# Kernel tuning notes

Measured on AMD Instinct MI355X. Metric: run time of the kernel, lower is better.

The kernel has to match this reference:

```python
"""Hybrid streaming-encoder layer: parallel gated branches (Griffin-style merge).

Inputs:  x   (BATCH, SEQ, D_MODEL) float32 residual stream
         mem (BATCH, MEM_LEN, D_MODEL) float32 fixed memory tokens
         per-layer parameters stacked on a leading DEPTH axis.
Output:  (BATCH, SEQ, D_MODEL) float32.

Per layer: h = RMSNorm(x); one combined input projection of h feeds three
branches -- forgetting attention (FoX), an S5 complex-diagonal state-space layer
(+GLU) and a 4-head cross-attention into mem. Each branch output is multiplied
by a SiLU gate of its own width, projected to D_MODEL, the three projections
are merged with per-channel sigmoid gates computed from h, followed by one
output projection and a residual add. A final RMSNorm closes the trunk.
"""
import math
import jax, jax.numpy as jnp
from jax import lax
import numpy as np

D_MODEL = 1024
BATCH = 4
SEQ = 8192
DEPTH = 1

MEM_LEN = 256
EPS = 1e-6
NEG = -1e30

FOX_HEAD_DIM = 64
D_FOX = 3 * D_MODEL // 4
FOX_HEADS = D_FOX // FOX_HEAD_DIM
Q_BLOCK = 128

D_S5 = 3 * D_MODEL // 4
S5_GROUP = 16
S5_GROUPS = D_S5 // S5_GROUP
S5_STATE = 64

D_MEM = D_MODEL // 2
MEM_HEADS = 4
MEM_HEAD_DIM = D_MEM // MEM_HEADS

N_BRANCH = 3
IN_SIZES = (D_FOX, D_FOX, D_FOX, FOX_HEADS, D_FOX,
            D_S5, D_S5,
            D_MEM, D_MEM,
            N_BRANCH * D_MODEL)
N_IN = sum(IN_SIZES)


def rms_norm(x, g):
    xf = x.astype(jnp.float32)
    y = xf * lax.rsqrt(jnp.mean(xf * xf, axis=-1, keepdims=True) + EPS)
    return (y * g.astype(jnp.float32)).astype(x.dtype)


def split_cols(z):
    offs = np.cumsum(np.array(IN_SIZES))[:-1].tolist()
    return jnp.split(z, offs, axis=-1)


def forgetting_attention(q, k, v, log_f):
    """q,k,v: (B,L,H,Dh); log_f: (B,L,H) float32 log forget gates.
    logit[t,s] = q_t.k_s/sqrt(Dh) + F_t - F_s for s<=t, F = cumsum(log_f)."""
    Bn, L, H, Dh = q.shape
    nb = L // Q_BLOCK
    F = jnp.cumsum(log_f, axis=1).transpose(0, 2, 1)
    kh = k.astype(jnp.float32).transpose(0, 2, 1, 3)
    vh = v.astype(jnp.float32).transpose(0, 2, 1, 3)
    qb = (q.astype(jnp.float32) * (Dh ** -0.5)).reshape(Bn, nb, Q_BLOCK, H, Dh).transpose(1, 0, 3, 2, 4)
    Fq = F.reshape(Bn, H, nb, Q_BLOCK).transpose(2, 0, 1, 3)
    starts = jnp.arange(nb, dtype=jnp.int32) * Q_BLOCK
    key_pos = jnp.arange(L, dtype=jnp.int32)

    def block(args):
        qi, Fi, s0 = args
        s = jnp.einsum('bhqd,bhkd->bhqk', qi, kh)
        s = s + Fi[..., None] - F[:, :, None, :]
        qpos = s0 + jnp.arange(Q_BLOCK, dtype=jnp.int32)
        s = jnp.where(key_pos[None, :] <= qpos[:, None], s, NEG)
        p = jax.nn.softmax(s, axis=-1)
        return jnp.einsum('bhqk,bhkd->bhqd', p, vh)

    out = lax.map(block, (qb, Fq, starts))
    return out.transpose(1, 0, 3, 2, 4).reshape(Bn, L, H * Dh).astype(q.dtype)


def s5_ssm(u, lam_re, lam_im, log_step, b_re, b_im, c_re, c_im, d_skip):
    """u: (B,L,D_S5). Groups of S5_GROUP channels drive a complex diagonal state
    of size S5_STATE (MIMO). ZOH discretisation; y = Re(C h) + D*u."""
    Bn, L, _ = u.shape
    f32 = jnp.float32
    uf = u.astype(f32).reshape(Bn, L, S5_GROUPS, S5_GROUP)
    step = jnp.exp(log_step.astype(f32))[:, None]
    lr, li = lam_re.astype(f32), lam_im.astype(f32)
    mag = jnp.exp(lr * step)
    ab_re, ab_im = mag * jnp.cos(li * step), mag * jnp.sin(li * step)
    den = lr * lr + li * li
    nr, ni = ab_re - 1.0, ab_im
    f_re = (nr * lr + ni * li) / den
    f_im = (ni * lr - nr * li) / den
    br, bi = b_re.astype(f32), b_im.astype(f32)
    bb_re = f_re[..., None] * br - f_im[..., None] * bi
    bb_im = f_re[..., None] * bi + f_im[..., None] * br
    x_re = jnp.einsum('gph,blgh->blgp', bb_re, uf)
    x_im = jnp.einsum('gph,blgh->blgp', bb_im, uf)
    a_re = jnp.broadcast_to(ab_re[None, None], (1, L, S5_GROUPS, S5_STATE))
    a_im = jnp.broadcast_to(ab_im[None, None], (1, L, S5_GROUPS, S5_STATE))

    def combine(e1, e2):
        a1r, a1i, b1r, b1i = e1
        a2r, a2i, b2r, b2i = e2
        return (a2r * a1r - a2i * a1i,
                a2r * a1i + a2i * a1r,
                a2r * b1r - a2i * b1i + b2r,
                a2r * b1i + a2i * b1r + b2i)

    _, _, h_re, h_im = lax.associative_scan(combine, (a_re, a_im, x_re, x_im), axis=1)
    y = (jnp.einsum('ghp,blgp->blgh', c_re.astype(f32), h_re)
         - jnp.einsum('ghp,blgp->blgh', c_im.astype(f32), h_im))
    y = y + d_skip.astype(f32).reshape(S5_GROUPS, S5_GROUP) * uf
    return y.reshape(Bn, L, D_S5).astype(u.dtype)


def memory_attention(q, mk, mv):
    """q: (B,L,Hm,Dm); mk,mv: (B,M,Hm,Dm)."""
    Bn, L = q.shape[:2]
    s = jnp.einsum('blhd,bmhd->bhlm', q.astype(jnp.float32), mk.astype(jnp.float32)) * (MEM_HEAD_DIM ** -0.5)
    p = jax.nn.softmax(s, axis=-1)
    o = jnp.einsum('bhlm,bmhd->blhd', p, mv.astype(jnp.float32))
    return o.reshape(Bn, L, D_MEM).astype(q.dtype)


def setup_inputs(seed: int = 0) -> dict:
    key = jax.random.key(seed)
    ks = jax.random.split(key, 24)
    f32 = jnp.float32
    nrm = lambda k, shape, scale: jax.random.normal(k, shape, f32) * scale
    x = nrm(ks[0], (BATCH, SEQ, D_MODEL), 1.0)
    mem = nrm(ks[1], (BATCH, MEM_LEN, D_MODEL), 1.0)
    g_norm = 1.0 + nrm(ks[2], (DEPTH, D_MODEL), 0.02)
    g_mem_norm = 1.0 + nrm(ks[3], (DEPTH, D_MODEL), 0.02)
    g_final = 1.0 + nrm(ks[4], (D_MODEL,), 0.02)
    w_in = nrm(ks[5], (DEPTH, D_MODEL, N_IN), D_MODEL ** -0.5)
    b_forget = jax.random.uniform(ks[6], (DEPTH, FOX_HEADS), f32, 1.0, 4.0)
    b_merge = nrm(ks[7], (DEPTH, N_BRANCH * D_MODEL), 0.01)
    w_mem_kv = nrm(ks[8], (DEPTH, D_MODEL, 2 * D_MEM), D_MODEL ** -0.5)
    lam_re = -0.5 + nrm(ks[9], (DEPTH, S5_GROUPS, S5_STATE), 0.01)
    lam_im = (math.pi * jnp.arange(S5_STATE, dtype=f32))[None, None, :] + nrm(ks[10], (DEPTH, S5_GROUPS, S5_STATE), 0.01)
    log_step = jax.random.uniform(ks[11], (DEPTH, S5_GROUPS), f32, math.log(1e-3), math.log(1e-1))
    s5_b_re = nrm(ks[12], (DEPTH, S5_GROUPS, S5_STATE, S5_GROUP), (2 * S5_GROUP) ** -0.5)
    s5_b_im = nrm(ks[13], (DEPTH, S5_GROUPS, S5_STATE, S5_GROUP), (2 * S5_GROUP) ** -0.5)
    s5_c_re = nrm(ks[14], (DEPTH, S5_GROUPS, S5_GROUP, S5_STATE), (2 * S5_STATE) ** -0.5)
    s5_c_im = nrm(ks[15], (DEPTH, S5_GROUPS, S5_GROUP, S5_STATE), (2 * S5_STATE) ** -0.5)
    s5_d = nrm(ks[16], (DEPTH, D_S5), 1.0)
    w_glu = nrm(ks[17], (DEPTH, D_S5, D_S5), D_S5 ** -0.5)
    b_glu = nrm(ks[18], (DEPTH, D_S5), 0.01)
    w_proj_fox = nrm(ks[19], (DEPTH, D_FOX, D_MODEL), D_FOX ** -0.5)
    w_proj_s5 = nrm(ks[20], (DEPTH, D_S5, D_MODEL), D_S5 ** -0.5)
    w_proj_mem = nrm(ks[21], (DEPTH, D_MEM, D_MODEL), D_MEM ** -0.5)
    w_out = nrm(ks[22], (DEPTH, D_MODEL, D_MODEL), D_MODEL ** -0.5)
    return {"x": x, "mem": mem, "g_norm": g_norm, "g_mem_norm": g_mem_norm, "g_final": g_final,
            "w_in": w_in, "b_forget": b_forget, "b_merge": b_merge, "w_mem_kv": w_mem_kv,
            "lam_re": lam_re, "lam_im": lam_im, "log_step": log_step,
            "s5_b_re": s5_b_re, "s5_b_im": s5_b_im, "s5_c_re": s5_c_re, "s5_c_im": s5_c_im,
            "s5_d": s5_d, "w_glu": w_glu, "b_glu": b_glu,
            "w_proj_fox": w_proj_fox, "w_proj_s5": w_proj_s5, "w_proj_mem": w_proj_mem, "w_out": w_out}


def reference(x, mem, g_norm, g_mem_norm, g_final, w_in, b_forget, b_merge, w_mem_kv,
              lam_re, lam_im, log_step, s5_b_re, s5_b_im, s5_c_re, s5_c_im, s5_d,
              w_glu, b_glu, w_proj_fox, w_proj_s5, w_proj_mem, w_out):
    Bn, L, _ = x.shape
    M = mem.shape[1]
    for l in range(DEPTH):
        h = rms_norm(x, g_norm[l])
        z = h @ w_in[l]
        q, k, v, fl, gf, u, gs, qm, gm, gl = split_cols(z)

        log_f = jax.nn.log_sigmoid(fl.astype(jnp.float32) + b_forget[l].astype(jnp.float32))
        y_fox = forgetting_attention(q.reshape(Bn, L, FOX_HEADS, FOX_HEAD_DIM),
                                     k.reshape(Bn, L, FOX_HEADS, FOX_HEAD_DIM),
                                     v.reshape(Bn, L, FOX_HEADS, FOX_HEAD_DIM), log_f)
        y_fox = y_fox * jax.nn.silu(gf)

        y_s5 = s5_ssm(u, lam_re[l], lam_im[l], log_step[l], s5_b_re[l], s5_b_im[l],
                      s5_c_re[l], s5_c_im[l], s5_d[l])
        y_s5 = jax.nn.gelu(y_s5)
        y_s5 = y_s5 * jax.nn.sigmoid(y_s5 @ w_glu[l] + b_glu[l])
        y_s5 = y_s5 * jax.nn.silu(gs)

        kv = rms_norm(mem, g_mem_norm[l]) @ w_mem_kv[l]
        mk, mv = jnp.split(kv, 2, axis=-1)
        y_mem = memory_attention(qm.reshape(Bn, L, MEM_HEADS, MEM_HEAD_DIM),
                                 mk.reshape(Bn, M, MEM_HEADS, MEM_HEAD_DIM),
                                 mv.reshape(Bn, M, MEM_HEADS, MEM_HEAD_DIM))
        y_mem = y_mem * jax.nn.silu(gm)

        gates = jax.nn.sigmoid(gl + b_merge[l]).reshape(Bn, L, N_BRANCH, D_MODEL)
        merged = (gates[:, :, 0] * (y_fox @ w_proj_fox[l])
                  + gates[:, :, 1] * (y_s5 @ w_proj_s5[l])
                  + gates[:, :, 2] * (y_mem @ w_proj_mem[l]))
        x = x + merged @ w_out[l]
    return rms_norm(x, g_final)
```

## Files before the change

kernel.hip:

```cpp
#include <hip/hip_runtime.h>
#include <hip/hip_cooperative_groups.h>
#include <stdint.h>
#include <stdio.h>
namespace cg = cooperative_groups;

#ifndef COOP
#define COOP 1
#define XCD_MODE 0
#endif

#define DI __device__ __forceinline__
#ifdef ONLY_PHASE
#define PH(n) ((n) == ONLY_PHASE && p.phase_lo <= (n) && (n) <= p.phase_hi)
#else
#define PH(n) (p.phase_lo <= (n) && (n) <= p.phase_hi)
#endif
#define SYNC_BEFORE(n)                                        \
  if (p.phase_lo < (n) && (n) <= p.phase_hi) {                \
    xcd_barrier(xb);                                          \
  }
typedef unsigned short u16;
using bf16x8 = __attribute__((ext_vector_type(8))) short;
using f32x4 = __attribute__((ext_vector_type(4))) float;
using u32x4 = __attribute__((ext_vector_type(4))) unsigned;
using u32x2 = __attribute__((ext_vector_type(2))) unsigned;

constexpr int T_ = 32768, L_ = 8192;
constexpr int LDS_BYTES = 73728;
constexpr int NPHASE = 9;

constexpr size_t MiB = 1u << 20;
constexpr float LOG2E = 1.4426950408889634f;
constexpr float QSCALE = 0.125f * LOG2E;
constexpr int KLD = 1088;
constexpr size_t OFF_H = 0;
constexpr size_t OFF_Q = 68 * MiB;
constexpr size_t OFF_GF = 116 * MiB;
constexpr size_t OFF_U = 164 * MiB;
constexpr size_t OFF_GS = 212 * MiB;
constexpr size_t OFF_YS5A = 260 * MiB;
constexpr size_t OFF_QM = 308 * MiB;
constexpr size_t OFF_GM = 340 * MiB;
constexpr size_t OFF_MERGED = 372 * MiB;
constexpr size_t OFF_WINT = 440 * MiB;
constexpr size_t OFF_WGLT = 453 * MiB;
constexpr size_t OFF_WKVT = 460 * MiB;
constexpr size_t OFF_WOUTT = 463 * MiB;
constexpr size_t OFF_WPFT = 466 * MiB;
constexpr size_t OFF_WPST = 468 * MiB;
constexpr size_t OFF_WPMT = 470 * MiB;
constexpr size_t OFF_WGLUT = 471 * MiB;
constexpr size_t OFF_MEMN = 473 * MiB;
constexpr size_t OFF_MK = 476 * MiB;
constexpr size_t OFF_MVT = 477 * MiB;
constexpr size_t OFF_LOGF = 478 * MiB;
constexpr size_t OFF_F = 480 * MiB;
constexpr size_t OFF_S5AB = 482 * MiB;
constexpr size_t OFF_S5BB = 483 * MiB;
constexpr size_t OFF_S5S = 484 * MiB;
constexpr size_t OFF_PART = 496 * MiB;
constexpr size_t OFF_GATE = OFF_GS;
constexpr size_t OFF_CTL = 498 * MiB;
constexpr size_t WS_END = 499 * MiB;

struct Params {
  const float *x, *mem, *g_norm, *g_mem_norm, *g_final, *w_in, *b_forget, *b_merge, *w_mem_kv;
  const float *lam_re, *lam_im, *log_step, *b_re, *b_im, *c_re, *c_im, *s5_d, *w_glu, *b_glu;
  const float *w_pf, *w_ps, *w_pm, *w_out;
  float* out;
  char* ws;
  int phase_lo, phase_hi;
};

DI unsigned pack2(float a, float b) {
  unsigned r;
  asm volatile("v_cvt_pk_bf16_f32 %0, %1, %2" : "=v"(r) : "v"(a), "v"(b));
  return r;
}
DI u32x4 pack8_mfma(float a0, float a1, float a2, float a3, float a4, float a5, float a6, float a7) {
  u32x4 r;
  asm volatile("v_cvt_pk_bf16_f32 %0, %4, %5\n\tv_cvt_pk_bf16_f32 %1, %6, %7\n\tv_cvt_pk_bf16_f32 %2, %8, %9\n\tv_cvt_pk_bf16_f32 %3, %10, %11\n\ts_nop 1"
               : "=&v"(r[0]), "=&v"(r[1]), "=&v"(r[2]), "=&v"(r[3])
               : "v"(a0), "v"(a1), "v"(a2), "v"(a3), "v"(a4), "v"(a5), "v"(a6), "v"(a7));
  return r;
}
DI u16 f2bf(float x) { return (u16)(pack2(x, x) & 0xffffu); }
DI float bflo(unsigned v) { return __uint_as_float(v << 16); }
DI float bfhi(unsigned v) { return __uint_as_float(v & 0xffff0000u); }
DI float sigmoidf_(float x) { return 1.f / (1.f + __expf(-x)); }
DI float siluf_(float x) { return x / (1.f + __expf(-x)); }
DI float gelu_tanh(float x) {
  float z = 0.7978845608028654f * (x + 0.044715f * x * x * x);
  float e = __expf(2.f * z);
  float th = 1.f - 2.f / (e + 1.f);
  return 0.5f * x * (1.f + th);
}
DI float wave_sum(float v) {
#pragma unroll
  for (int o = 32; o > 0; o >>= 1) v += __shfl_xor(v, o);
  return v;
}
DI f32x4 mfma16(bf16x8 a, bf16x8 b, f32x4 c) { return __builtin_amdgcn_mfma_f32_16x16x32_bf16(a, b, c, 0, 0, 0); }

template <bool SWAP, int DEPTH = 1, bool LEAN = false>
DI void gemm_core(f32x4 (&acc)[4][4], const u16* __restrict__ A, int lda, const u16* __restrict__ Bt, int ldb, int K, char* smem) {
  const int tid = threadIdx.x, lane = tid & 63, w = tid >> 6, wr = w >> 1, wc = w & 1, l15 = lane & 15, g = lane >> 4;
  const int lrow = tid >> 3, lch = tid & 7;
  const char* ap = (const char*)A;
  const char* bp = (const char*)Bt;
  const unsigned aoff = (unsigned)(lrow * lda + lch * 8) * 2u;
  const unsigned boff = (unsigned)(lrow * ldb + lch * 8) * 2u;
  u32x4 ra0[4], rb0[4], ra1[4], rb1[4];
  const int nk = K >> 6;
#define G_LOAD(RA, RB, KT)                                                        \
  _Pragma("unroll") for (int c = 0; c < 4; ++c) {                                 \
    RA[c] = *(const u32x4*)(ap + ((size_t)c * 64 * lda + (KT) * 128) + aoff);     \
    RB[c] = *(const u32x4*)(bp + ((size_t)c * 64 * ldb + (KT) * 128) + boff);     \
  }
#define G_STORE(RA, RB, BO)                                                       \
  _Pragma("unroll") for (int c = 0; c < 4; ++c) {                                 \
    *(u32x4*)(wbase + (BO) + c * 32 * 128) = RA[c];                               \
    *(u32x4*)(wbase + (BO) + 16384 + c * 32 * 128) = RB[c];                       \
  }
#define G_COMPUTE_FULL(BO)                                                             \
  {                                                                               \
    bf16x8 af[2][4], bfr[2][4];                                                   \
    _Pragma("unroll") for (int i = 0; i < 4; ++i) af[0][i] = *(const bf16x8*)(ard0 + (BO) + i * 16 * 128);  \
    _Pragma("unroll") for (int j = 0; j < 4; ++j) bfr[0][j] = *(const bf16x8*)(brd0 + (BO) + j * 16 * 128); \
    _Pragma("unroll") for (int i = 0; i < 4; ++i) af[1][i] = *(const bf16x8*)(ard1 + (BO) + i * 16 * 128);  \
    _Pragma("unroll") for (int j = 0; j < 4; ++j) bfr[1][j] = *(const bf16x8*)(brd1 + (BO) + j * 16 * 128); \
    __builtin_amdgcn_sched_barrier(0);                                            \
    __builtin_amdgcn_s_setprio(1);                                                \
    _Pragma("unroll") for (int s = 0; s < 2; ++s)                                 \
      _Pragma("unroll") for (int i = 0; i < 4; ++i)                               \
        _Pragma("unroll") for (int j = 0; j < 4; ++j)                             \
          acc[i][j] = SWAP ? mfma16(bfr[s][j], af[s][i], acc[i][j]) : mfma16(af[s][i], bfr[s][j], acc[i][j]); \
    __builtin_amdgcn_s_setprio(0);                                                \
  }
#define G_COMPUTE_LEAN(BO)                                                        \
  _Pragma("unroll") for (int s = 0; s < 2; ++s) {                                 \
    bf16x8 af[4];                                                                 \
    _Pragma("unroll") for (int i = 0; i < 4; ++i) af[i] = *(const bf16x8*)((s ? ard1 : ard0) + (BO) + i * 16 * 128);  \
    _Pragma("unroll") for (int j = 0; j < 4; ++j) {                               \
      const bf16x8 bfr = *(const bf16x8*)((s ? brd1 : brd0) + (BO) + j * 16 * 128);   \
      _Pragma("unroll") for (int i = 0; i < 4; ++i)                               \
        acc[i][j] = SWAP ? mfma16(bfr, af[i], acc[i][j]) : mfma16(af[i], bfr, acc[i][j]); \
    }                                                                             \
  }
#define G_COMPUTE(BO) if constexpr (LEAN) { G_COMPUTE_LEAN(BO) } else { G_COMPUTE_FULL(BO) }
  char* wbase = smem + lrow * 128 + ((lch ^ ((lrow >> 1) & 7)) << 4);
  const int hsw = l15 >> 1;
  const char* ard0 = smem + (wr * 64 + l15) * 128 + ((g ^ hsw) << 4);
  const char* ard1 = smem + (wr * 64 + l15) * 128 + (((4 + g) ^ hsw) << 4);
  const char* brd0 = smem + 16384 + (wc * 64 + l15) * 128 + ((g ^ hsw) << 4);
  const char* brd1 = smem + 16384 + (wc * 64 + l15) * 128 + (((4 + g) ^ hsw) << 4);
  if constexpr (DEPTH == 2) {
    G_LOAD(ra0, rb0, 0);
    G_LOAD(ra1, rb1, 1);
    G_STORE(ra0, rb0, 0);
    __syncthreads();
    for (int kt = 0; kt < nk; kt += 2) {
      if (kt + 2 < nk) G_LOAD(ra0, rb0, kt + 2);
      __builtin_amdgcn_sched_barrier(0);
      G_COMPUTE(0);
      __builtin_amdgcn_sched_barrier(0);
      G_STORE(ra1, rb1, 32768);
      __syncthreads();
      if (kt + 3 < nk) G_LOAD(ra1, rb1, kt + 3);
      __builtin_amdgcn_sched_barrier(0);
      G_COMPUTE(32768);
      __builtin_amdgcn_sched_barrier(0);
      if (kt + 2 < nk) G_STORE(ra0, rb0, 0);
      __syncthreads();
    }
  } else if constexpr (LEAN) {
#define G_LOADH(P, OFF, LD, KT)                                                   \
  _Pragma("unroll") for (int c = 0; c < 4; ++c) ra0[c] = *(const u32x4*)((P) + ((size_t)c * 64 * (LD) + (KT) * 128) + (OFF));
#define G_STOREH(BO)                                                              \
  _Pragma("unroll") for (int c = 0; c < 4; ++c) *(u32x4*)(wbase + (BO) + c * 32 * 128) = ra0[c];
#define G_COMPUTE_S(BO, S)                                                        \
  {                                                                               \
    bf16x8 af[4];                                                                 \
    _Pragma("unroll") for (int i = 0; i < 4; ++i) af[i] = *(const bf16x8*)((S ? ard1 : ard0) + (BO) + i * 16 * 128);  \
    _Pragma("unroll") for (int j = 0; j < 4; ++j) {                               \
      const bf16x8 bfr = *(const bf16x8*)((S ? brd1 : brd0) + (BO) + j * 16 * 128);   \
      _Pragma("unroll") for (int i = 0; i < 4; ++i)                               \
        acc[i][j] = SWAP ? mfma16(bfr, af[i], acc[i][j]) : mfma16(af[i], bfr, acc[i][j]); \
    }                                                                             \
  }
#define G_HALF(CUR, NXT, KTN)                                                     \
  {                                                                               \
    const int ktn_ = (KTN) < nk ? (KTN) : nk - 1;                                 \
    G_LOADH(ap, aoff, lda, ktn_)                                                  \
    __builtin_amdgcn_sched_barrier(0);                                            \
    G_COMPUTE_S(CUR, 0)                                                           \
    __builtin_amdgcn_sched_barrier(0);                                            \
    G_STOREH(NXT)                                                                 \
    G_LOADH(bp, boff, ldb, ktn_)                                                  \
    __builtin_amdgcn_sched_barrier(0);                                            \
    G_COMPUTE_S(CUR, 1)                                                           \
    __builtin_amdgcn_sched_barrier(0);                                            \
    G_STOREH((NXT) + 16384)                                                       \
    __syncthreads();                                                              \
  }
    G_LOADH(ap, aoff, lda, 0)
    G_STOREH(0)
    G_LOADH(bp, boff, ldb, 0)
    G_STOREH(16384)
    __syncthreads();
    for (int kt = 0; kt < nk; kt += 2) {
      G_HALF(0, 32768, kt + 1)
      G_HALF(32768, 0, kt + 2)
    }
#undef G_LOADH
#undef G_STOREH
#undef G_COMPUTE_S
#undef G_HALF
  } else {
    const int grow = w * 8 + (lane >> 3);
    const int glc = (lane & 7) ^ ((w * 4 + (lane >> 4)) & 7);
    const unsigned gaoff = (unsigned)(grow * lda + glc * 8) * 2u;
    const unsigned gboff = (unsigned)(grow * ldb + glc * 8) * 2u;
    char* gl = smem + w * 1024 + lane * 16;
#define G_GLDS(KT, BO)                                                            \
  _Pragma("unroll") for (int c = 0; c < 4; ++c) {                                 \
    __builtin_amdgcn_global_load_lds((const unsigned*)(ap + ((size_t)c * 64 * lda + (size_t)(KT) * 128) + gaoff),          \
                                     (unsigned*)(gl + (BO) + c * 4096), 16, 0, 0);                                          \
    __builtin_amdgcn_global_load_lds((const unsigned*)(bp + ((size_t)c * 64 * ldb + (size_t)(KT) * 128) + gboff),          \
                                     (unsigned*)(gl + (BO) + 16384 + c * 4096), 16, 0, 0);                                  \
  }
    G_GLDS(0, 0)
    __syncthreads();
    for (int kt = 0; kt < nk; kt += 2) {
      G_GLDS(kt + 1, 32768)
      __builtin_amdgcn_sched_barrier(0);
      G_COMPUTE(0);
      __syncthreads();
      { const int k2 = (kt + 2 < nk) ? kt + 2 : nk - 1; G_GLDS(k2, 0) }
      __builtin_amdgcn_sched_barrier(0);
      G_COMPUTE(32768);
      __syncthreads();
    }
#undef G_GLDS
  }
#undef G_LOAD
#undef G_STORE
#undef G_COMPUTE
#undef G_COMPUTE_FULL
#undef G_COMPUTE_LEAN
}

DI void zero_acc(f32x4 (&acc)[4][4]) {
#pragma unroll
  for (int i = 0; i < 4; ++i)
#pragma unroll
    for (int j = 0; j < 4; ++j) acc[i][j] = f32x4{0.f, 0.f, 0.f, 0.f};
}

DI void swz(int v, int NT, int GN, int& mt, int& nt) {
#if XCD_MODE == 0
  int xcd = v & 7, j = v >> 3;
#else
  int xcd = (v & 511) >> 6, j = ((v >> 9) << 6) + (v & 63);
#endif
  int per_mg = 8 * NT;
  int mg = j / per_mg, r = j - mg * per_mg;
  int ng = r / (8 * GN), wv = r - ng * (8 * GN);
  mt = xcd * 32 + mg * 8 + (wv & 7);
  nt = ng * GN + (wv >> 3);
}

DI void epi_rowmajor(const f32x4 (&acc)[4][4], u16* dst, int ld, int m0, int c0, int mode, char* smem) {
  const int tid = threadIdx.x, lane = tid & 63, w = tid >> 6, wr = w >> 1, wc = w & 1, l15 = lane & 15, g = lane >> 4;
#pragma unroll
  for (int i = 0; i < 4; ++i) {
    const int row = wr * 64 + i * 16 + l15;
#pragma unroll
    for (int j = 0; j < 4; ++j) {
      f32x4 v = acc[i][j];
      if (mode == 1) { v[0] *= QSCALE; v[1] *= QSCALE; v[2] *= QSCALE; v[3] *= QSCALE; }
      else if (mode == 2) { v[0] = siluf_(v[0]); v[1] = siluf_(v[1]); v[2] = siluf_(v[2]); v[3] = siluf_(v[3]); }
      u32x2 o = {pack2(v[0], v[1]), pack2(v[2], v[3])};
      *(u32x2*)(smem + row * 272 + (wc * 64 + j * 16 + g * 4) * 2) = o;
    }
  }
  __syncthreads();
#pragma unroll
  for (int c = 0; c < 8; ++c) {
    const int id = c * 256 + tid, row = id >> 4, ch = id & 15;
    const u32x4 v = *(const u32x4*)(smem + row * 272 + ch * 16);
    *(u32x4*)(dst + (size_t)(m0 + row) * ld + c0 + ch * 8) = v;
  }
  __syncthreads();
}
DI void epi_rowmajor_direct(const f32x4 (&acc)[4][4], u16* dst, int ld, int m0, int c0, int mode) {
  const int tid = threadIdx.x, lane = tid & 63, w = tid >> 6, wr = w >> 1, wc = w & 1, l15 = lane & 15, g = lane >> 4;
#pragma unroll
  for (int i = 0; i < 4; ++i) {
    const size_t row = (size_t)(m0 + wr * 64 + i * 16 + l15);
#pragma unroll
    for (int j = 0; j < 4; ++j) {
      f32x4 v = acc[i][j];
      if (mode == 1) { v[0] *= QSCALE; v[1] *= QSCALE; v[2] *= QSCALE; v[3] *= QSCALE; }
      else if (mode == 2) { v[0] = siluf_(v[0]); v[1] = siluf_(v[1]); v[2] = siluf_(v[2]); v[3] = siluf_(v[3]); }
      u32x2 o = {pack2(v[0], v[1]), pack2(v[2], v[3])};
      *(u32x2*)(dst + row * ld + c0 + wc * 64 + j * 16 + g * 4) = o;
    }
  }
}
DI void epi_transposed(const f32x4 (&acc)[4][4], u16* dst, int m0, int c0, int H, int lgDh, int lgLk) {
  const int tid = threadIdx.x, lane = tid & 63, w = tid >> 6, wr = w >> 1, wc = w & 1, l15 = lane & 15, g = lane >> 4;
#pragma unroll
  for (int i = 0; i < 4; ++i) {
    const int token = m0 + wr * 64 + i * 16 + g * 4;
    const int bidx = token >> lgLk, tl = token & ((1 << lgLk) - 1);
#pragma unroll
    for (int j = 0; j < 4; ++j) {
      const int col = c0 + wc * 64 + j * 16 + l15;
      const int head = col >> lgDh, d = col & ((1 << lgDh) - 1);
      f32x4 v = acc[i][j];
      u32x2 o = {pack2(v[0], v[1]), pack2(v[2], v[3])};
      *(u32x2*)(dst + ((((((size_t)bidx * H + head) << lgDh) + d) << lgLk) + tl)) = o;
    }
  }
}

template <int D, bool FOX, bool PF, int NQ>
DI void attn_item(const u16* __restrict__ qbase, int ldq, const u16* __restrict__ kbase, int ldk,
                  const u16* __restrict__ vtbase, int ldv, const float* __restrict__ Fseq, int q0, int nkv,
                  const u16* __restrict__ gate, u16* outp, float scale, float kmaxv, char* smem) {
  const int tid = threadIdx.x, lane = tid & 63, w = tid >> 6, l15 = lane & 15, g = lane >> 4;
  constexpr int KROW = D * 2 + 16;
  constexpr int KBYTES = 64 * KROW;
  constexpr int VBYTES = D * 144;
  constexpr int BUF = KBYTES + VBYTES + 256;
  constexpr int NL = D / 32;
  constexpr int KCH = D / 8;
  static_assert(2 * BUF <= LDS_BYTES, "attn lds");

  bf16x8 qf[NQ][D / 32];
#pragma unroll
  for (int qi = 0; qi < NQ; ++qi)
#pragma unroll
    for (int s = 0; s < D / 32; ++s)
      qf[qi][s] = *(const bf16x8*)(qbase + (size_t)(w * (16 * NQ) + qi * 16 + l15) * ldq + s * 32 + g * 8);
  float fq[NQ];
#pragma unroll
  for (int qi = 0; qi < NQ; ++qi) fq[qi] = FOX ? Fseq[q0 + w * (16 * NQ) + qi * 16 + l15] : 0.f;
  f32x4 ot[D / 16][NQ];
#pragma unroll
  for (int dt = 0; dt < D / 16; ++dt)
#pragma unroll
    for (int qi = 0; qi < NQ; ++qi) ot[dt][qi] = f32x4{0, 0, 0, 0};
  float mrun[NQ], lsum[NQ];
#pragma unroll
  for (int qi = 0; qi < NQ; ++qi) { mrun[qi] = -1e30f; lsum[qi] = 0.f; }
  float qk[NQ];
#pragma unroll
  for (int qi = 0; qi < NQ; ++qi) {
    float ss = 0.f;
    if (FOX) {
#pragma unroll
      for (int s = 0; s < D / 32; ++s)
#pragma unroll
        for (int e = 0; e < 8; ++e) {
          const float v = __uint_as_float(((unsigned)(unsigned short)qf[qi][s][e]) << 16);
          ss += v * v;
        }
      ss += __shfl_xor(ss, 16);
      ss += __shfl_xor(ss, 32);
    }
    qk[qi] = sqrtf(ss) * kmaxv * 1.002f + 1e-3f;
  }
  int* flags = (int*)(smem + 73664);

  u32x4 kr[NL], vr[NL];
  f32x4 fr = {0, 0, 0, 0};
#define krow(c) (((c) * 256 + tid) / KCH)
#define kch(c) (((c) * 256 + tid) % KCH)
#define vrow(c) (((c) * 256 + tid) >> 3)
#define vch(c) (tid & 7)
#define ATT_LOAD(J)                                                                                   \
  {                                                                                                   \
    const int s0_ = (J) * 64;                                                                         \
    _Pragma("unroll") for (int c = 0; c < NL; ++c) {                                                  \
      kr[c] = *(const u32x4*)(kbase + (size_t)(s0_ + krow(c)) * ldk + kch(c) * 8);                    \
      vr[c] = *(const u32x4*)(vtbase + (size_t)vrow(c) * ldv + s0_ + vch(c) * 8);                     \
    }                                                                                                 \
    if (FOX && tid < 16) fr = *(const f32x4*)(Fseq + s0_ + tid * 4);                                  \
  }
#define ATT_STORE(BO)                                                                                 \
// ... 328 lines not shown
  u16* WoutT = (u16*)(ws + OFF_WOUTT);
  u16* WpfT = (u16*)(ws + OFF_WPFT);
  u16* WpsT = (u16*)(ws + OFF_WPST);
  u16* WpmT = (u16*)(ws + OFF_WPMT);
  u16* WgluT = (u16*)(ws + OFF_WGLUT);
  u16* memn = (u16*)(ws + OFF_MEMN);
  u16* mkbuf = (u16*)(ws + OFF_MK);
  u16* mvT = (u16*)(ws + OFF_MVT);
  float* logf = (float*)(ws + OFF_LOGF);
  float* Fbuf = (float*)(ws + OFF_F);
  float2* abar = (float2*)(ws + OFF_S5AB);
  float* bbar = (float*)(ws + OFF_S5BB);
  float2* Sst = (float2*)(ws + OFF_S5S);
  float* part = (float*)(ws + OFF_PART);
  unsigned* ctl = (unsigned*)(ws + OFF_CTL);
  u16* kbuf = (u16*)p.out;
  u16* vT = (u16*)((char*)p.out + 48 * MiB);

  {
    if (PH(0)) {
      TIDVARS
      if (bid == 0 && tid < 128) ctl[tid] = 0u;
      float* tile = (float*)smem;
      for (int ti = bid; ti < 3344; ti += nblk) {
        const float* src; int ld, col0, K; u16* dst; int tt;
        if (ti < 576) { src = p.w_in; ld = 8716; col0 = 0; K = 1024; dst = WinT; tt = ti; }
        else if (ti < 1408) { src = p.w_in; ld = 8716; col0 = 2316; K = 1024; dst = WinT + (size_t)2304 * KLD; tt = ti - 576; }
        else if (ti < 2176) { src = p.w_in; ld = 8716; col0 = 5644; K = 1024; dst = WglT; tt = ti - 1408; }
        else if (ti < 2432) { src = p.w_mem_kv; ld = 1024; col0 = 0; K = 1024; dst = WkvT; tt = ti - 2176; }
        else if (ti < 2688) { src = p.w_out; ld = 1024; col0 = 0; K = 1024; dst = WoutT; tt = ti - 2432; }
        else if (ti < 2880) { src = p.w_pf; ld = 1024; col0 = 0; K = 768; dst = WpfT; tt = ti - 2688; }
        else if (ti < 3072) { src = p.w_ps; ld = 1024; col0 = 0; K = 768; dst = WpsT; tt = ti - 2880; }
        else if (ti < 3200) { src = p.w_pm; ld = 1024; col0 = 0; K = 512; dst = WpmT; tt = ti - 3072; }
        else { src = p.w_glu; ld = 768; col0 = 0; K = 768; dst = WgluT; tt = ti - 3200; }
        const int nkt = K >> 6;
        const int dld = (K == 1024) ? KLD : K;
        const int k0 = (tt % nkt) * 64, n0 = (tt / nkt) * 64;
#pragma unroll 4
        for (int i = 0; i < 16; ++i) {
          int k = i * 4 + w, n = lane;
          tile[k * 65 + n] = src[(size_t)(k0 + k) * ld + col0 + n0 + n];
        }
        __syncthreads();
#pragma unroll 4
        for (int i = 0; i < 16; ++i) {
          int n = i * 4 + w, k = lane;
          dst[(size_t)(n0 + n) * dld + k0 + k] = f2bf(tile[k * 65 + n]);
        }
        __syncthreads();
      }
      float* wfl = (float*)smem;
      for (int idx = tid; idx < 12288; idx += 256) {
        int k = idx / 12, j = idx - k * 12;
        wfl[j * 1024 + k] = p.w_in[(size_t)k * 8716 + 2304 + j];
      }
      __syncthreads();
      for (int row = bid * 4 + w; row < T_ + 1024; row += nblk * 4) {
        const bool isx = row < T_;
        const float* src = isx ? p.x + (size_t)row * 1024 : p.mem + (size_t)(row - T_) * 1024;
        const float* gsrc = isx ? p.g_norm : p.g_mem_norm;
        u16* dst = isx ? hbuf + (size_t)row * KLD : memn + (size_t)(row - T_) * KLD;
        float4 xv[4];
        float ss = 0.f;
#pragma unroll
        for (int i = 0; i < 4; ++i) {
          xv[i] = *(const float4*)(src + i * 256 + lane * 4);
          ss += xv[i].x * xv[i].x + xv[i].y * xv[i].y + xv[i].z * xv[i].z + xv[i].w * xv[i].w;
        }
        ss = wave_sum(ss);
        const float rstd = rsqrtf(ss * (1.f / 1024.f) + 1e-6f);
#pragma unroll
        for (int i = 0; i < 4; ++i) {
          float4 gv = *(const float4*)(gsrc + i * 256 + lane * 4);
          xv[i].x *= rstd * gv.x; xv[i].y *= rstd * gv.y; xv[i].z *= rstd * gv.z; xv[i].w *= rstd * gv.w;
          u32x2 o = {pack2(xv[i].x, xv[i].y), pack2(xv[i].z, xv[i].w)};
          *(u32x2*)(dst + i * 256 + lane * 4) = o;
        }
        if (isx) {
          float myfl = 0.f;
#pragma unroll
          for (int j = 0; j < 12; ++j) {
            float a = 0.f;
#pragma unroll
            for (int i = 0; i < 4; ++i) {
              float4 wv = *(const float4*)(wfl + j * 1024 + i * 256 + lane * 4);
              a += xv[i].x * wv.x + xv[i].y * wv.y + xv[i].z * wv.z + xv[i].w * wv.w;
            }
            a = wave_sum(a);
            if (lane == j) myfl = a;
          }
          if (lane < 12) {
            float xx = myfl + p.b_forget[lane];
            float lf = fminf(xx, 0.f) - log1pf(__expf(-fabsf(xx)));
            const int b = row >> 13, t = row & (L_ - 1);
            logf[(size_t)(b * 12 + lane) * L_ + t] = lf;
          }
        }
      }
      {
        const int gid = bid * 256 + tid;
        if (gid < 3072) {
          const int g = gid >> 6;
          const float step = expf(p.log_step[g]);
          const float lr = p.lam_re[gid], li = p.lam_im[gid];
          const float mag = expf(lr * step);
          const float ar = mag * cosf(li * step), ai = mag * sinf(li * step);
          const float den = lr * lr + li * li;
          const float nr = ar - 1.f, ni = ai;
          const float fr = (nr * lr + ni * li) / den, fi = (ni * lr - nr * li) / den;
          abar[gid] = make_float2(ar, ai);
#pragma unroll
          for (int h = 0; h < 16; ++h) {
            const float br = p.b_re[(size_t)gid * 16 + h], bi = p.b_im[(size_t)gid * 16 + h];
            bbar[(size_t)gid * 32 + h] = fr * br - fi * bi;
            bbar[(size_t)gid * 32 + 16 + h] = fr * bi + fi * br;
          }
        }
      }
      __syncthreads();
    }
    SYNC_BEFORE(1);
    if (PH(1)) {
      TIDVARS
      float* sm = (float*)smem;
      for (int seq = bid; seq < 48; seq += nblk) {
        const float* src = logf + (size_t)seq * L_ + tid * 32;
        float* dst = Fbuf + (size_t)seq * L_ + tid * 32;
        float v[32];
#pragma unroll
        for (int i = 0; i < 8; ++i) {
          float4 t = *(const float4*)(src + i * 4);
          v[4 * i] = t.x; v[4 * i + 1] = t.y; v[4 * i + 2] = t.z; v[4 * i + 3] = t.w;
        }
        float run = 0.f;
#pragma unroll
        for (int i = 0; i < 32; ++i) { run += v[i]; v[i] = run; }
        float incl = run;
#pragma unroll
        for (int o = 1; o < 64; o <<= 1) {
          float t = __shfl_up(incl, o);
          if (lane >= o) incl += t;
        }
        if (lane == 63) sm[w] = incl;
        __syncthreads();
        float base = incl - run;
        for (int w2 = 0; w2 < w; ++w2) base += sm[w2];
#pragma unroll
        for (int i = 0; i < 8; ++i) {
          float4 t = make_float4((v[4 * i] + base) * LOG2E, (v[4 * i + 1] + base) * LOG2E, (v[4 * i + 2] + base) * LOG2E, (v[4 * i + 3] + base) * LOG2E);
          *(float4*)(dst + i * 4) = t;
        }
        __syncthreads();
      }
      for (int pn = 0;; ++pn) {
        int v;
        if (nblk == 512) {
          const int i_ = bid >> 3, x_ = bid & 7;
          int j_;
          if (pn < 20) j_ = 64 * pn + i_;
          else if (i_ < 32 && pn < 24) j_ = 1280 + 32 * (pn - 20) + i_;
          else if (i_ < 8 && pn == 24) j_ = 1408 + i_;
          else break;
          v = j_ * 8 + x_;
        } else {
          v = bid + pn * nblk;
          if (v >= 11264 + 64) break;
        }
        const u16 *A, *Bt;
        int m0, n0;
        bool kvtile = v >= 11264;
        if (!kvtile) {
          int mt, nt;
          swz(v, 44, 4, mt, nt);
          m0 = mt * 128; n0 = nt * 128;
          A = hbuf + (size_t)m0 * KLD; Bt = WinT + (size_t)n0 * KLD;
        } else {
          int kv = v - 11264;
          m0 = (kv >> 3) * 128; n0 = (kv & 7) * 128;
          A = memn + (size_t)m0 * KLD; Bt = WkvT + (size_t)n0 * KLD;
        }
        const bool transp = kvtile ? (n0 >= 512) : (n0 >= 1536 && n0 < 2304);
        f32x4 acc[4][4];
        zero_acc(acc);
        if (transp) {
          gemm_core<false, 1>(acc, A, KLD, Bt, KLD, 1024, smem);
          if (kvtile) epi_transposed(acc, mvT, m0, n0 - 512, 4, 7, 8);
          else epi_transposed(acc, vT, m0, n0 - 1536, 12, 6, 13);
        } else {
          gemm_core<true>(acc, A, KLD, Bt, KLD, 1024, smem);
          u16* dst; int ld, c0, mode;
          if (kvtile) { dst = mkbuf; ld = 512; c0 = n0; mode = 0; }
          else if (n0 < 768) { dst = qbuf; ld = 768; c0 = n0; mode = 1; }
          else if (n0 < 1536) { dst = kbuf; ld = 768; c0 = n0 - 768; mode = 0; }
          else if (n0 < 3072) { dst = gfbuf; ld = 768; c0 = n0 - 2304; mode = 2; }
          else if (n0 < 3840) { dst = ubuf; ld = 768; c0 = n0 - 3072; mode = 0; }
          else if (n0 < 4608) { dst = gsbuf; ld = 768; c0 = n0 - 3840; mode = 2; }
          else if (n0 < 5120) { dst = qmbuf; ld = 512; c0 = n0 - 4608; mode = 0; }
          else { dst = gmbuf; ld = 512; c0 = n0 - 5120; mode = 2; }
          epi_rowmajor(acc, dst, ld, m0, c0, mode, smem);
          if (!kvtile && n0 >= 768 && n0 < 1536) {
            float mxv = 0.f;
#pragma unroll
            for (int i = 0; i < 4; ++i) {
              float ss = 0.f;
#pragma unroll
              for (int j = 0; j < 4; ++j)
#pragma unroll
                for (int r = 0; r < 4; ++r) {
                  const float v = __uint_as_float(((unsigned)f2bf(acc[i][j][r])) << 16);
                  ss += v * v;
                }
              ss += __shfl_xor(ss, 16);
              ss += __shfl_xor(ss, 32);
              mxv = fmaxf(mxv, ss);
            }
#pragma unroll
            for (int o = 1; o < 16; o <<= 1) mxv = fmaxf(mxv, __shfl_xor(mxv, o));
            if (lane == 0) atomicMax(&ctl[(m0 >> 13) * 12 + ((n0 - 768) >> 6) + (w & 1)], __float_as_uint(mxv));
          }
        }
      }
    }
    SYNC_BEFORE(2);
    if (PH(2)) {
      TIDVARS
      int* qslot = (int*)(smem + 73696);
#define NEXT_ITEM(CTR)                                        \
      {                                                       \
        if (tid == 0) *qslot = (int)atomicAdd(&ctl[CTR], 1u); \
        __syncthreads();                                      \
        it = *qslot;                                          \
        __syncthreads();                                      \
      }
      int it;
      for (;;) {
        NEXT_ITEM(64);
        if (it >= 3072) break;
        {
#ifndef NO_FOX
          const int qt = 63 - it / 48, bh = it % 48, b = bh / 12, h = bh % 12;
          const int q0 = qt * 128;
          const size_t qoff = ((size_t)(b * L_ + q0)) * 768 + h * 64;
          attn_item<64, true, true, 2>(qbuf + qoff, 768, kbuf + (size_t)b * L_ * 768 + h * 64, 768,
                              vT + (size_t)(b * 12 + h) * 64 * L_, L_, Fbuf + (size_t)(b * 12 + h) * L_, q0, 2 * qt + 2,
                              gfbuf + qoff, qbuf + qoff, 1.f, sqrtf(__uint_as_float(ctl[b * 12 + h])), smem);
#endif
        }
      }
      for (;;) {
        NEXT_ITEM(65);
        if (it >= 2048) break;
        {
#ifndef NO_MEM
          const int im = it;
          const int hm = im & 3, qt = (im >> 2) & 127, b = im >> 9;
          const int q0 = qt * 64;
          const size_t qoff = ((size_t)(b * L_ + q0)) * 512 + hm * 128;
          attn_item<128, false, false, 1>(qmbuf + qoff, 512, mkbuf + (size_t)b * 256 * 512 + hm * 128, 512,
                                mvT + (size_t)(b * 4 + hm) * 128 * 256, 256, nullptr, q0, 4,
                                gmbuf + qoff, qmbuf + qoff, 0.08838834764831845f * LOG2E, 0.f, smem);
#endif
        }
      }
      for (;;) {
        NEXT_ITEM(66);
        if (it >= 1536) break;
        {
#ifndef NO_S5P1
          const int wi = it * 4 + w;
          const int g = wi % 48, cg = (wi / 48) & 31, b = wi / (48 * 32);
          char* xs = smem + w * 12800;
          const int gp = g * 64 + lane;
          bf16x8 ah[8], al[8];
          s5_load_bfrag(bbar, g, l15, g4, ah, al);
          const float2 ab = abar[gp];
#pragma unroll 1
          for (int ci = 0; ci < 4; ++ci) {
          const int c = cg * 4 + ci;
          const u16* ub0 = ubuf + ((size_t)(b * L_ + c * 64 + l15)) * 768 + g * 16;
          u32x4 uq[4];
#pragma unroll
          for (int sub = 0; sub < 4; ++sub) {
            uq[sub] = u32x4{0u, 0u, 0u, 0u};
            if (g4 < 2) uq[sub] = *(const u32x4*)(ub0 + (size_t)sub * 16 * 768 + g4 * 8);
          }
          float hr = 0.f, hi = 0.f;
#pragma unroll
          for (int sub = 0; sub < 4; ++sub) {
            s5_xsub(uq[sub], ah, al, xs, l15, g4);
            asm volatile("s_waitcnt lgkmcnt(0)" ::: "memory");
#pragma unroll
            for (int tt = 0; tt < 16; ++tt) {
              const float xr = *(const float*)(xs + tt * 528 + lane * 4);
              const float xi = *(const float*)(xs + tt * 528 + 256 + lane * 4);
              const float nhr = ab.x * hr - ab.y * hi + xr;
              const float nhi = ab.x * hi + ab.y * hr + xi;
              hr = nhr; hi = nhi;
            }
            asm volatile("s_waitcnt lgkmcnt(0)" ::: "memory");
          }
          Sst[((size_t)(b * 128 + c) * 48 + g) * 64 + lane] = make_float2(hr, hi);
          }
          __syncthreads();
#endif
        }
      }
    }
    SYNC_BEFORE(3);
    if (PH(3)) {
      TIDVARS
      for (int wi = bid * 4 + w; wi < 192; wi += nblk * 4) {
        const int g = wi % 48, b = wi / 48;
        const float2 ab = abar[g * 64 + lane];
        float a64r = ab.x, a64i = ab.y;
#pragma unroll
        for (int q = 0; q < 6; ++q) {
          const float nr = a64r * a64r - a64i * a64i, ni = 2.f * a64r * a64i;
          a64r = nr; a64i = ni;
        }
        float2* sp = Sst + ((size_t)(b * 128) * 48 + g) * 64 + lane;
        float hr = 0.f, hi = 0.f;
        for (int cc = 0; cc < 128; cc += 16) {
          float2 sv[16];
#pragma unroll
          for (int q = 0; q < 16; ++q) sv[q] = sp[(size_t)(cc + q) * 48 * 64];
#pragma unroll
          for (int q = 0; q < 16; ++q) {
            sp[(size_t)(cc + q) * 48 * 64] = make_float2(hr, hi);
            const float nhr = a64r * hr - a64i * hi + sv[q].x;
            const float nhi = a64r * hi + a64i * hr + sv[q].y;
            hr = nhr; hi = nhi;
          }
        }
      }
    }
    SYNC_BEFORE(4);
    if (PH(4)) {
      TIDVARS
      for (int it = bid; it < 1536; it += nblk) {
        const int wi = it * 4 + w;
        const int g = wi % 48, cg = (wi / 48) & 31, b = wi / (48 * 32);
        char* xs = smem + w * 12800;
        char* stt = xs + 8448;
        const int gp = g * 64 + lane;
        bf16x8 ah[8], al[8];
        s5_load_bfrag(bbar, g, l15, g4, ah, al);
        const float2 ab = abar[gp];
        bf16x8 cf[4];
#pragma unroll
        for (int s = 0; s < 4; ++s) {
          const float* cs = (s < 2 ? p.c_re : p.c_im) + (size_t)(g * 16 + l15) * 64 + (s & 1) * 32 + g4 * 8;
          float4 t0 = *(const float4*)cs, t1 = *(const float4*)(cs + 4);
// ... 252 lines not shown
```

Before: 1.827 ms.

## Prefetch next tile's first K-slice into LDS during current tile's last step

In the phase-1 input-projection tile loop, the GEMM core now issues global-to-LDS loads for the first K-slice of the next persistent tile during the final K iteration, in place of a redundant reload. The following tile then skips its initial load and barrier. The row-major epilogue is moved to the second LDS half so it does not overwrite the prefetched data. This hides the pipeline-fill latency between consecutive tiles, at the cost of extra address computation and an implicit dependence on LDS staying intact through the epilogue and any code between tiles.

```diff
diff --git a/kernel.hip b/kernel.hip
--- a/kernel.hip
+++ b/kernel.hip
@@ -102,8 +102,9 @@
 }
 DI f32x4 mfma16(bf16x8 a, bf16x8 b, f32x4 c) { return __builtin_amdgcn_mfma_f32_16x16x32_bf16(a, b, c, 0, 0, 0); }
 
-template <bool SWAP, int DEPTH = 1, bool LEAN = false>
-DI void gemm_core(f32x4 (&acc)[4][4], const u16* __restrict__ A, int lda, const u16* __restrict__ Bt, int ldb, int K, char* smem) {
+template <bool SWAP, int DEPTH = 1, bool LEAN = false, bool NEXTPF = false>
+DI void gemm_core(f32x4 (&acc)[4][4], const u16* __restrict__ A, int lda, const u16* __restrict__ Bt, int ldb, int K, char* smem,
+                  bool preloaded = false, const u16* An = nullptr, int ldan = 0, const u16* Btn = nullptr, int ldbn = 0) {
   const int tid = threadIdx.x, lane = tid & 63, w = tid >> 6, wr = w >> 1, wc = w & 1, l15 = lane & 15, g = lane >> 4;
   const int lrow = tid >> 3, lch = tid & 7;
   const char* ap = (const char*)A;
@@ -229,14 +230,31 @@
     __builtin_amdgcn_global_load_lds((const unsigned*)(bp + ((size_t)c * 64 * ldb + (size_t)(KT) * 128) + gboff),          \
                                      (unsigned*)(gl + (BO) + 16384 + c * 4096), 16, 0, 0);                                  \
   }
-    G_GLDS(0, 0)
-    __syncthreads();
+    if (!(NEXTPF && preloaded)) {
+      G_GLDS(0, 0)
+      __syncthreads();
+    }
     for (int kt = 0; kt < nk; kt += 2) {
       G_GLDS(kt + 1, 32768)
       __builtin_amdgcn_sched_barrier(0);
       G_COMPUTE(0);
       __syncthreads();
-      { const int k2 = (kt + 2 < nk) ? kt + 2 : nk - 1; G_GLDS(k2, 0) }
+      if constexpr (!NEXTPF) {
+        const int k2 = (kt + 2 < nk) ? kt + 2 : nk - 1;
+        G_GLDS(k2, 0)
+      } else if (kt + 2 < nk) {
+        G_GLDS(kt + 2, 0)
+      } else if (An) {
+        const char* apn = (const char*)An;
+        const char* bpn = (const char*)Btn;
+        const unsigned gan = (unsigned)(grow * ldan + glc * 8) * 2u;
+        const unsigned gbn = (unsigned)(grow * ldbn + glc * 8) * 2u;
+#pragma unroll
+        for (int c = 0; c < 4; ++c) {
+          __builtin_amdgcn_global_load_lds((const unsigned*)(apn + ((size_t)c * 64 * ldan) + gan), (unsigned*)(gl + c * 4096), 16, 0, 0);
+          __builtin_amdgcn_global_load_lds((const unsigned*)(bpn + ((size_t)c * 64 * ldbn) + gbn), (unsigned*)(gl + 16384 + c * 4096), 16, 0, 0);
+        }
+      }
       __builtin_amdgcn_sched_barrier(0);
       G_COMPUTE(32768);
       __syncthreads();
@@ -871,42 +889,58 @@
         }
         __syncthreads();
       }
+#define P1_V(PN, VOUT)                                                     \
+      {                                                                    \
+        VOUT = -1;                                                         \
+        if (nblk == 512) {                                                 \
+          const int i_ = bid >> 3, x_ = bid & 7;                           \
+          int j_ = -1;                                                     \
+          if ((PN) < 20) j_ = 64 * (PN) + i_;                              \
+          else if (i_ < 32 && (PN) < 24) j_ = 1280 + 32 * ((PN) - 20) + i_; \
+          else if (i_ < 8 && (PN) == 24) j_ = 1408 + i_;                   \
+          if (j_ >= 0) VOUT = j_ * 8 + x_;                                 \
+        } else {                                                           \
+          const int v_ = bid + (PN) * nblk;                                \
+          if (v_ < 11264 + 64) VOUT = v_;                                  \
+        }                                                                  \
+      }
+#define P1_OPS(V, AO, BO_, M0O, N0O, KVO)                                  \
+      {                                                                    \
+        KVO = (V) >= 11264;                                                \
+        if (!KVO) {                                                        \
+          int mt_, nt_;                                                    \
+          swz((V), 44, 4, mt_, nt_);                                       \
+          M0O = mt_ * 128; N0O = nt_ * 128;                                \
+          AO = hbuf + (size_t)M0O * KLD; BO_ = WinT + (size_t)N0O * KLD;   \
+        } else {                                                           \
+          const int kv_ = (V) - 11264;                                     \
+          M0O = (kv_ >> 3) * 128; N0O = (kv_ & 7) * 128;                   \
+          AO = memn + (size_t)M0O * KLD; BO_ = WkvT + (size_t)N0O * KLD;   \
+        }                                                                  \
+      }
       for (int pn = 0;; ++pn) {
         int v;
-        if (nblk == 512) {
-          const int i_ = bid >> 3, x_ = bid & 7;
-          int j_;
-          if (pn < 20) j_ = 64 * pn + i_;
-          else if (i_ < 32 && pn < 24) j_ = 1280 + 32 * (pn - 20) + i_;
-          else if (i_ < 8 && pn == 24) j_ = 1408 + i_;
-          else break;
-          v = j_ * 8 + x_;
-        } else {
-          v = bid + pn * nblk;
-          if (v >= 11264 + 64) break;
-        }
+        P1_V(pn, v)
+        if (v < 0) break;
         const u16 *A, *Bt;
         int m0, n0;
-        bool kvtile = v >= 11264;
-        if (!kvtile) {
-          int mt, nt;
-          swz(v, 44, 4, mt, nt);
-          m0 = mt * 128; n0 = nt * 128;
-          A = hbuf + (size_t)m0 * KLD; Bt = WinT + (size_t)n0 * KLD;
-        } else {
-          int kv = v - 11264;
-          m0 = (kv >> 3) * 128; n0 = (kv & 7) * 128;
-          A = memn + (size_t)m0 * KLD; Bt = WkvT + (size_t)n0 * KLD;
+        bool kvtile;
+        P1_OPS(v, A, Bt, m0, n0, kvtile)
+        const u16 *An = nullptr, *Btn = nullptr;
+        {
+          int vn;
+          P1_V(pn + 1, vn)
+          if (vn >= 0) { int m0n_, n0n_; bool kvn_; P1_OPS(vn, An, Btn, m0n_, n0n_, kvn_) (void)m0n_; (void)n0n_; (void)kvn_; }
         }
         const bool transp = kvtile ? (n0 >= 512) : (n0 >= 1536 && n0 < 2304);
         f32x4 acc[4][4];
         zero_acc(acc);
         if (transp) {
-          gemm_core<false, 1>(acc, A, KLD, Bt, KLD, 1024, smem);
+          gemm_core<false, 1, false, true>(acc, A, KLD, Bt, KLD, 1024, smem, pn > 0, An, KLD, Btn, KLD);
           if (kvtile) epi_transposed(acc, mvT, m0, n0 - 512, 4, 7, 8);
           else epi_transposed(acc, vT, m0, n0 - 1536, 12, 6, 13);
         } else {
-          gemm_core<true>(acc, A, KLD, Bt, KLD, 1024, smem);
+          gemm_core<true, 1, false, true>(acc, A, KLD, Bt, KLD, 1024, smem, pn > 0, An, KLD, Btn, KLD);
           u16* dst; int ld, c0, mode;
           if (kvtile) { dst = mkbuf; ld = 512; c0 = n0; mode = 0; }
           else if (n0 < 768) { dst = qbuf; ld = 768; c0 = n0; mode = 1; }
@@ -916,7 +950,7 @@
           else if (n0 < 4608) { dst = gsbuf; ld = 768; c0 = n0 - 3840; mode = 2; }
           else if (n0 < 5120) { dst = qmbuf; ld = 512; c0 = n0 - 4608; mode = 0; }
           else { dst = gmbuf; ld = 512; c0 = n0 - 5120; mode = 2; }
-          epi_rowmajor(acc, dst, ld, m0, c0, mode, smem);
+          epi_rowmajor(acc, dst, ld, m0, c0, mode, smem + 32768);
           if (!kvtile && n0 >= 768 && n0 < 1536) {
             float mxv = 0.f;
 #pragma unroll
```

After: 1.812 ms. No clear change (-0.8%).
